# Optimization experiments

Hardware: AMD Instinct MI355X
Metric: run time of the kernel (lower is better)

Reference implementation:

```python
import jax
import jax.numpy as jnp
from jax import lax
import numpy as np

D_MODEL = 2048
BATCH = 8
SEQ = 2048
DEPTH = 2

N_A_LAYERS = DEPTH // 2
N_B_LAYERS = DEPTH - N_A_LAYERS

DEEPNORM_ALPHA = (2 * DEPTH) ** 0.25
DEEPNORM_BETA = (8 * DEPTH) ** -0.25
LN_EPS = 1e-5
MACARON_WEIGHT = 0.5

D_FF = ((8 * D_MODEL // 3 + 255) // 256) * 256

RET_HEADS = 8
RET_QK_DIM = D_MODEL // RET_HEADS
RET_V_DIM = 2 * D_MODEL // RET_HEADS
RET_CHUNK = 128
RET_ROPE_BASE = 10000.0

NSA_HEADS = 16
NSA_KV_GROUPS = 4
NSA_HEAD_DIM = D_MODEL // NSA_HEADS
NSA_HEADS_PER_GROUP = NSA_HEADS // NSA_KV_GROUPS
CMP_BLOCK = 32
CMP_STRIDE = 16
CMP_HIDDEN = 4 * NSA_HEAD_DIM
SLC_BLOCK = 64
SLC_TOP = 8
WINDOW = 512
NSA_QUERY_BLOCK = 64
FORCE_BONUS = 1e4

ROPE_THETA = 500000.0
ROPE_DIMS = NSA_HEAD_DIM // 4

NEG_INF = -1e30


def layer_norm(x, g, b):
    xf = x.astype(jnp.float32)
    mu = jnp.mean(xf, axis=-1, keepdims=True)
    var = jnp.mean(jnp.square(xf - mu), axis=-1, keepdims=True)
    return ((xf - mu) * lax.rsqrt(var + LN_EPS) * g.astype(jnp.float32) + b.astype(jnp.float32)).astype(x.dtype)


def swiglu(x, w_in, w_out):
    a, u = jnp.split(x @ w_in, 2, axis=-1)
    return (jax.nn.silu(a) * u) @ w_out


def rotary(x, pos, rot_dims, theta):
    half = rot_dims // 2
    inv_freq = jnp.power(jnp.float32(theta), -jnp.arange(half, dtype=jnp.float32) / half)
    ang = pos.astype(jnp.float32)[:, None] * inv_freq[None, :]
    cos, sin = jnp.cos(ang), jnp.sin(ang)
    xf = x.astype(jnp.float32)
    x1, x2 = xf[..., :half], xf[..., half:rot_dims]
    out = jnp.concatenate([x1 * cos - x2 * sin, x2 * cos + x1 * sin, xf[..., rot_dims:]], axis=-1)
    return out.astype(x.dtype)


def retention(x, w_in, gn_g, gn_b, w_out):
    bsz, t_len, _ = x.shape
    h, dk, dv = RET_HEADS, RET_QK_DIM, RET_V_DIM
    proj = x @ w_in
    q, k, v, g = jnp.split(proj, [h * dk, 2 * h * dk, 2 * h * dk + h * dv], axis=-1)
    heads = lambda t, d: t.reshape(bsz, t_len, h, d).transpose(0, 2, 1, 3)
    pos = jnp.arange(t_len)
    q = rotary(heads(q, dk), pos, dk, RET_ROPE_BASE).astype(jnp.float32)
    k = rotary(heads(k, dk), pos, dk, RET_ROPE_BASE).astype(jnp.float32) * (dk ** -0.5)
    v = heads(v, dv).astype(jnp.float32)

    log_gamma = jnp.log(1.0 - jnp.power(2.0, -5.0 - jnp.arange(h, dtype=jnp.float32)))
    c = RET_CHUNK
    n_chunks = t_len // c
    idx = jnp.arange(c, dtype=jnp.float32)
    diff = idx[:, None] - idx[None, :]
    decay_inner = jnp.where(diff >= 0, jnp.exp(log_gamma[:, None, None] * jnp.maximum(diff, 0.0)), 0.0)
    xi = jnp.exp(log_gamma[:, None] * (idx + 1.0))[..., None]
    zeta = jnp.exp(log_gamma[:, None] * (c - 1.0 - idx))[..., None]
    gamma_c = jnp.exp(log_gamma * c)[:, None, None]

    chunk = lambda t: t.reshape(bsz, h, n_chunks, c, t.shape[-1]).transpose(2, 0, 1, 3, 4)

    def step(state, inp):
        qi, ki, vi = inp
        s = jnp.einsum('bhnd,bhmd->bhnm', qi, ki) * decay_inner
        inner = jnp.einsum('bhnm,bhmv->bhnv', s, vi)
        cross = jnp.einsum('bhnd,bhdv->bhnv', qi, state) * xi
        new_state = jnp.einsum('bhmd,bhmv->bhdv', ki * zeta, vi) + gamma_c * state
        return new_state, inner + cross

    state0 = jnp.zeros((bsz, h, dk, dv), jnp.float32)
    _, out = lax.scan(step, state0, (chunk(q), chunk(k), chunk(v)))
    out = out.transpose(1, 0, 3, 2, 4).reshape(bsz, t_len, h, dv)
    mu = jnp.mean(out, axis=-1, keepdims=True)
    var = jnp.mean(jnp.square(out - mu), axis=-1, keepdims=True)
    gn = (out - mu) * lax.rsqrt(var + LN_EPS)
    gn = gn.reshape(bsz, t_len, h * dv) * gn_g.astype(jnp.float32) + gn_b.astype(jnp.float32)
    y = jax.nn.silu(g.astype(jnp.float32)) * gn
    return y.astype(x.dtype) @ w_out


def nsa_shared_kv(h, kv_w, cmp_pos, cmp_w1, cmp_b1, cmp_w2):
    bsz, t_len, _ = h.shape
    g, hd = NSA_KV_GROUPS, NSA_HEAD_DIM
    kv = (h @ kv_w).reshape(bsz, t_len, 6, g, hd).transpose(2, 0, 3, 1, 4)
    n_cmp = (t_len - CMP_BLOCK) // CMP_STRIDE + 1
    blk = jnp.arange(n_cmp)[:, None] * CMP_STRIDE + jnp.arange(CMP_BLOCK)[None, :]
    blocks = kv[0:2][:, :, :, blk, :] + cmp_pos[:, None, None, None]
    flat = blocks.reshape(2, bsz, g, n_cmp, CMP_BLOCK * hd)
    hid = jax.nn.gelu(jnp.einsum('cbgnf,cfe->cbgne', flat, cmp_w1) + cmp_b1[:, None, None, None])
    comp = jnp.einsum('cbgne,ced->cbgnd', hid, cmp_w2)
    pos = jnp.arange(t_len)
    cmp_end = jnp.arange(n_cmp) * CMP_STRIDE + CMP_BLOCK - 1
    k_cmp = rotary(comp[0], cmp_end, ROPE_DIMS, ROPE_THETA)
    v_cmp = comp[1]
    k_slc = rotary(kv[2], pos, ROPE_DIMS, ROPE_THETA)
    k_win = rotary(kv[4], pos, ROPE_DIMS, ROPE_THETA)
    return (k_cmp, v_cmp, k_slc, kv[3], k_win, kv[5])


def overlap_matrix(t_len):
    n_cmp = (t_len - CMP_BLOCK) // CMP_STRIDE + 1
    n_slc = t_len // SLC_BLOCK
    cs = np.arange(n_cmp)[:, None] * CMP_STRIDE
    ss = np.arange(n_slc)[None, :] * SLC_BLOCK
    return jnp.asarray(((cs < ss + SLC_BLOCK) & (cs + CMP_BLOCK > ss)).astype(np.float32))


def nsa_attention(x, kvs, w_in, w_out):
    k_cmp, v_cmp, k_slc, v_slc, k_win, v_win = kvs
    bsz, t_len, _ = x.shape
    h, g, hg, hd = NSA_HEADS, NSA_KV_GROUPS, NSA_HEADS_PER_GROUP, NSA_HEAD_DIM
    proj = x @ w_in
    q = proj[..., :h * hd].reshape(bsz, t_len, g, hg, hd).transpose(0, 2, 3, 1, 4)
    gates = jax.nn.sigmoid(proj[..., h * hd:].astype(jnp.float32)).reshape(bsz, t_len, g, hg, 3).transpose(0, 2, 3, 1, 4)
    pos = jnp.arange(t_len)
    q = rotary(q, pos, ROPE_DIMS, ROPE_THETA) * (hd ** -0.5)

    n_cmp = k_cmp.shape[2]
    cmp_end = jnp.arange(n_cmp) * CMP_STRIDE + CMP_BLOCK - 1
    cmp_mask = cmp_end[None, :] <= pos[:, None]
    has_cmp = jnp.any(cmp_mask, axis=-1).astype(jnp.float32)[:, None]
    s_cmp = jnp.einsum('bgitd,bgnd->bgitn', q, k_cmp).astype(jnp.float32)
    p_cmp = jax.nn.softmax(jnp.where(cmp_mask, s_cmp, NEG_INF), axis=-1) * has_cmp
    o_cmp = jnp.einsum('bgitn,bgnd->bgitd', p_cmp.astype(v_cmp.dtype), v_cmp)

    n_slc = t_len // SLC_BLOCK
    top = min(SLC_TOP, n_slc)
    p_slc = jnp.einsum('bgitn,nj->bgtj', p_cmp, overlap_matrix(t_len))
    blk_ids = jnp.arange(n_slc)
    cur = pos // SLC_BLOCK
    valid = (blk_ids * SLC_BLOCK)[None, :] <= pos[:, None]
    forced = (blk_ids[None, :] == 0) | (blk_ids[None, :] == cur[:, None]) | (blk_ids[None, :] == cur[:, None] - 1)
    score = jnp.where(valid, p_slc + jnp.where(forced, FORCE_BONUS, 0.0), -1.0)
    _, sel_idx = lax.top_k(score, top)

    k_slc_blk = k_slc.reshape(bsz, g, n_slc, SLC_BLOCK, hd)
    v_slc_blk = v_slc.reshape(bsz, g, n_slc, SLC_BLOCK, hd)
    pad = ((0, 0), (0, 0), (WINDOW, 0), (0, 0))
    k_win_pad = jnp.pad(k_win, pad)
    v_win_pad = jnp.pad(v_win, pad)
    qb_len = NSA_QUERY_BLOCK
    n_qb = t_len // qb_len
    gather = jax.vmap(jax.vmap(lambda kb, ib: kb[ib]))

    def block_fn(qb):
        s0 = qb * qb_len
        q_b = lax.dynamic_slice_in_dim(q, s0, qb_len, axis=3)
        t_b = s0 + jnp.arange(qb_len)
        idx_b = lax.dynamic_slice_in_dim(sel_idx, s0, qb_len, axis=2)
        kg = gather(k_slc_blk, idx_b).reshape(bsz, g, qb_len, top * SLC_BLOCK, hd)
        vg = gather(v_slc_blk, idx_b).reshape(bsz, g, qb_len, top * SLC_BLOCK, hd)
        tok = (idx_b[..., None] * SLC_BLOCK + jnp.arange(SLC_BLOCK)).reshape(bsz, g, qb_len, top * SLC_BLOCK)
        m_slc = tok <= t_b[:, None]
        s = jnp.einsum('bgiqd,bgqkd->bgiqk', q_b, kg).astype(jnp.float32)
        p = jax.nn.softmax(jnp.where(m_slc[:, :, None], s, NEG_INF), axis=-1)
        o_s = jnp.einsum('bgiqk,bgqkd->bgiqd', p.astype(vg.dtype), vg)
        kw = lax.dynamic_slice_in_dim(k_win_pad, s0, WINDOW + qb_len, axis=2)
        vw = lax.dynamic_slice_in_dim(v_win_pad, s0, WINDOW + qb_len, axis=2)
        kpos = s0 - WINDOW + jnp.arange(WINDOW + qb_len)
        m_win = (kpos[None, :] >= 0) & (kpos[None, :] <= t_b[:, None]) & (kpos[None, :] > t_b[:, None] - WINDOW)
        sw = jnp.einsum('bgiqd,bgkd->bgiqk', q_b, kw).astype(jnp.float32)
        pw = jax.nn.softmax(jnp.where(m_win, sw, NEG_INF), axis=-1)
        o_w = jnp.einsum('bgiqk,bgkd->bgiqd', pw.astype(vw.dtype), vw)
        return o_s, o_w

    o_slc, o_win = lax.map(block_fn, jnp.arange(n_qb))
    o_slc = jnp.moveaxis(o_slc, 0, 3).reshape(bsz, g, hg, t_len, hd)
    o_win = jnp.moveaxis(o_win, 0, 3).reshape(bsz, g, hg, t_len, hd)

    o = gates[..., 0:1] * o_cmp + gates[..., 1:2] * o_slc + gates[..., 2:3] * o_win
    o = o.astype(x.dtype).transpose(0, 3, 1, 2, 4).reshape(bsz, t_len, h * hd)
    return o @ w_out


def setup_inputs(seed: int = 0) -> dict:
    key = jax.random.key(seed)
    ks = jax.random.split(key, 24)
    f32 = jnp.float32

    def w(k, shape, fan_in, scale=1.0):
        return jax.random.normal(k, shape, f32) * (scale * fan_in ** -0.5)

    ret_cols = 2 * RET_HEADS * RET_QK_DIM + 2 * RET_HEADS * RET_V_DIM
    nsa_cols = NSA_HEADS * NSA_HEAD_DIM + 3 * NSA_HEADS
    return {
        "x": jax.random.normal(ks[0], (BATCH, SEQ, D_MODEL), f32),
        "ln_g": 1.0 + 0.02 * jax.random.normal(ks[1], (DEPTH, 3, D_MODEL), f32),
        "ln_b": 0.02 * jax.random.normal(ks[2], (DEPTH, 3, D_MODEL), f32),
        "ffn1_w_in": w(ks[3], (DEPTH, D_MODEL, 2 * D_FF), D_MODEL),
        "ffn1_w_out": w(ks[4], (DEPTH, D_FF, D_MODEL), D_FF, DEEPNORM_BETA),
        "ffn2_w_in": w(ks[5], (DEPTH, D_MODEL, 2 * D_FF), D_MODEL),
        "ffn2_w_out": w(ks[6], (DEPTH, D_FF, D_MODEL), D_FF, DEEPNORM_BETA),
        "ret_w_in": w(ks[7], (N_A_LAYERS, D_MODEL, ret_cols), D_MODEL),
        "ret_gn_g": 1.0 + 0.02 * jax.random.normal(ks[8], (N_A_LAYERS, RET_HEADS * RET_V_DIM), f32),
# ... rest of the reference not shown
```

## Files before the change

kernel.hip:

```cpp
#include <hip/hip_runtime.h>
#include <hip/hip_cooperative_groups.h>
#include <cstdint>
#include <cstdio>
namespace cg = cooperative_groups;

#define LAS __attribute__((address_space(3)))
typedef unsigned short bf16_t;
typedef short bf16x8 __attribute__((ext_vector_type(8)));
typedef short s16x4 __attribute__((ext_vector_type(4)));
typedef float f32x4 __attribute__((ext_vector_type(4)));
typedef float f32x16 __attribute__((ext_vector_type(16)));
typedef unsigned u32x4 __attribute__((ext_vector_type(4)));
typedef unsigned u32x2 __attribute__((ext_vector_type(2)));
typedef LAS unsigned char* ldsp;

constexpr int BATCH = 8, T = 2048, D = 2048, M = BATCH * T, FF = 5632;
constexpr int RETC = 12288;
constexpr int KVC = 3072, NQC = 2304;
constexpr float ALPHA = 1.41421356237f, LN_EPS = 1e-5f;
constexpr float QSCALE = 0.08838834764831845f * 1.4426950408889634f;
constexpr int RC = 64;

constexpr size_t MiB = 1u << 20;
constexpr size_t W_FFN1_IN = 0;
constexpr size_t W_FFN1_OUT = W_FFN1_IN + (size_t)2 * FF * D * 2;
constexpr size_t W_FFN2_IN = W_FFN1_OUT + (size_t)D * FF * 2;
constexpr size_t W_FFN2_OUT = W_FFN2_IN + (size_t)2 * FF * D * 2;
constexpr size_t W_X0 = W_FFN2_OUT + (size_t)D * FF * 2;
constexpr size_t W_RET_IN = W_X0;
constexpr size_t W_RET_OUT = W_RET_IN + (size_t)RETC * D * 2;
constexpr size_t W_KV = W_RET_OUT + (size_t)D * 4096 * 2;
constexpr size_t W_CMP1 = W_KV + (size_t)KVC * D * 2;
constexpr size_t W_END0 = W_CMP1 + (size_t)1024 * 4096 * 2;
constexpr size_t W_NSA_Q = W_X0;
constexpr size_t W_NSA_OUT = W_NSA_Q + (size_t)NQC * D * 2;
constexpr size_t WS_XB = 216 * MiB;
constexpr size_t WS_KV = 280 * MiB;
constexpr size_t WS_R = 376 * MiB;
constexpr size_t WS_KC = 760 * MiB, WS_VC = 761 * MiB;
constexpr size_t WS_ROPE_R = 762 * MiB;
constexpr size_t WS_ROPE_N = 764 * MiB;
constexpr size_t WS_CNT = 765 * MiB;
constexpr size_t WS_XBUF = 766 * MiB;
static_assert(W_END0 <= WS_XB, "weights region");
constexpr size_t R_H = 0;
constexpr size_t R_ACMP = 0;
constexpr size_t R_HC = 64 * MiB;
constexpr size_t R_QN = 0;
constexpr size_t R_O = 72 * MiB;

constexpr int LDS_BYTES = 143360;

__device__ __forceinline__ int opaque_tid() { int t = threadIdx.x; asm volatile("" : "+v"(t)); return t; }
__device__ __forceinline__ int rfl(int v) { return __builtin_amdgcn_readfirstlane(v); }
__device__ __forceinline__ unsigned f2bf(float f) { unsigned u = __builtin_bit_cast(unsigned, f); return (u + 0x7fffu + ((u >> 16) & 1u)) >> 16; }
__device__ __forceinline__ unsigned pk2(float lo, float hi) { unsigned r; asm volatile("v_cvt_pk_bf16_f32 %0, %1, %2" : "=v"(r) : "v"(lo), "v"(hi)); return r; }
__device__ __forceinline__ float bf2f(unsigned short b) { return __builtin_bit_cast(float, (unsigned)b << 16); }
__device__ __forceinline__ float bflo(unsigned w) { return __builtin_bit_cast(float, w << 16); }
__device__ __forceinline__ float bfhi(unsigned w) { return __builtin_bit_cast(float, w & 0xffff0000u); }
__device__ __forceinline__ float ex2(float x) { return __builtin_amdgcn_exp2f(x); }
__device__ __forceinline__ float siluf(float a) { return a * __builtin_amdgcn_rcpf(1.f + ex2(-1.4426950408889634f * a)); }
__device__ __forceinline__ float sigmf(float a) { return __builtin_amdgcn_rcpf(1.f + ex2(-1.4426950408889634f * a)); }
__device__ __forceinline__ float gelu_tanh(float x) {
    const float u = 0.7978845608028654f * (x + 0.044715f * x * x * x);
    const float e = ex2(2.8853900817779268f * u);
    const float th = 1.f - 2.f * __builtin_amdgcn_rcpf(e + 1.f);
    return 0.5f * x * (1.f + th);
}
__device__ __forceinline__ float wave_sum(float v) {
#pragma unroll
    for (int o = 1; o < 64; o <<= 1) v += __shfl_xor(v, o);
    return v;
}
__device__ __forceinline__ f32x4 mfma16(bf16x8 a, bf16x8 b, f32x4 c) { return __builtin_amdgcn_mfma_f32_16x16x32_bf16(a, b, c, 0, 0, 0); }
__device__ __forceinline__ f32x16 mfma32(bf16x8 a, bf16x8 b, f32x16 c) { return __builtin_amdgcn_mfma_f32_32x32x16_bf16(a, b, c, 0, 0, 0); }
typedef short v4i16_t __attribute__((ext_vector_type(4)));
__device__ __forceinline__ s16x4 trrd(ldsp p) { return __builtin_bit_cast(s16x4, __builtin_amdgcn_ds_read_tr16_b64_v4i16((LAS v4i16_t*)p)); }
__device__ __forceinline__ bf16x8 cat8(s16x4 lo, s16x4 hi) { return (bf16x8){lo[0], lo[1], lo[2], lo[3], hi[0], hi[1], hi[2], hi[3]}; }
__device__ __forceinline__ int vcu_of() { const int G = gridDim.x, bx = blockIdx.x; return (G % 8 == 0) ? (bx % 8) * (G / 8) + bx / 8 : bx; }

namespace pg8 {
constexpr int BM = 256, BK = 64, HALF = 128, HTB = HALF * BK * 2, STAGE_BYTES = 8 * HTB, NXCD = 8, WGM = 8;
__host__ __device__ __forceinline__ int lds_byte(int r, int c) { const int st = (r >> 4) * 2 + (c >> 5), rr = r & 15, cc = c & 31, ob = rr * 64 + cc * 2; return st * 1024 + (ob ^ (((ob >> 9) & 1) << 5)); }
__host__ __device__ __forceinline__ void stage_rc(int b, int& R, int& C) { const int st = b / 1024, sb = b % 1024, swz = sb ^ (((sb >> 9) & 1) << 5); R = (st >> 1) * 16 + swz / 64; C = (st & 1) * 32 + (swz % 64) / 2; }
__host__ __device__ __forceinline__ int perm32(int rho) { const int n = rho >> 4, i = rho & 15; return 8 * (i >> 2) + 4 * n + (i & 3); }
struct Unit { int pm, pn; };
struct Gemm { const bf16_t* A; const bf16_t* Bt; int M, N, K, lda; };
struct StaticOrder {
    int nM, nN, nwg, G, c;
    __device__ void init(int M_, int N_, int G_, int c_) { nM = M_ / BM; nN = N_ / BM; nwg = nM * nN; G = G_; c = c_; }
    __device__ bool next(int i, Unit& u) const {
        const long L = (long)i * G + c; if (L >= nwg) return false;
        int wgid = (int)L; { const int q = nwg / NXCD, r = nwg % NXCD, xcd = wgid % NXCD, off = wgid / NXCD; wgid = (xcd < r ? xcd * (q + 1) : r * (q + 1) + (xcd - r) * q) + off; }
        const int nig = WGM * nN, gid = wgid / nig, fm = gid * WGM, gsz = (nM - fm) < WGM ? (nM - fm) : WGM;
        u.pm = fm + ((wgid % nig) % gsz); u.pn = (wgid % nig) / gsz; return true;
    }
};
struct CmpOrder {
    int G, c;
    __device__ bool next(int i, Unit& u) const { const int L = i * G + c; if (L >= 64) return false; const int cc = L >> 5, r = L & 31; u.pm = cc * 16 + (r >> 1); u.pn = cc * 2 + (r & 1); return true; }
};

enum { EPI_SWIGLU = 0, EPI_RESID = 1, EPI_RET = 2, EPI_KV = 3, EPI_NSAQ = 4, EPI_CMP1 = 5 };
template <int MODE> struct Epi {
    static constexpr bool PERM = (MODE == EPI_SWIGLU || MODE == EPI_RET || MODE == EPI_CMP1);
    void* out; const float* src; int ldc; float alpha, beta; const float* tcos; const float* tsin;
    __device__ __forceinline__ void operator()(f32x4 (&acc)[2][2][4][2], const Unit& u, int wr, int wc, int fr, int fq) const {
        if constexpr (MODE == EPI_SWIGLU) {
            bf16_t* O = (bf16_t*)out; const int col0 = u.pn * 128 + wc * 32 + 8 * fq;
#pragma unroll
            for (int ai = 0; ai < 2; ++ai)
#pragma unroll
                for (int m = 0; m < 4; ++m) {
                    const int row = u.pm * BM + ai * HALF + wr * 64 + m * 16 + fr;
                    const f32x4 a0 = acc[ai][0][m][0], a1 = acc[ai][0][m][1], u0 = acc[ai][1][m][0], u1 = acc[ai][1][m][1];
                    u32x4 w; w.x = pk2(siluf(a0[0]) * u0[0], siluf(a0[1]) * u0[1]); w.y = pk2(siluf(a0[2]) * u0[2], siluf(a0[3]) * u0[3]);
                    w.z = pk2(siluf(a1[0]) * u1[0], siluf(a1[1]) * u1[1]); w.w = pk2(siluf(a1[2]) * u1[2], siluf(a1[3]) * u1[3]);
                    *(u32x4*)(O + (size_t)row * ldc + col0) = w;
                }
        } else if constexpr (MODE == EPI_RESID) {
            float* Y = (float*)out; const int col0 = u.pn * BM + wc * 32 + 4 * fq;
#pragma unroll
            for (int ai = 0; ai < 2; ++ai)
#pragma unroll
                for (int m = 0; m < 4; ++m) {
                    const int row = u.pm * BM + ai * HALF + wr * 64 + m * 16 + fr; const size_t off = (size_t)row * ldc + col0;
#pragma unroll
                    for (int bj = 0; bj < 2; ++bj)
#pragma unroll
                        for (int n = 0; n < 2; ++n) { const f32x4 x = *(const f32x4*)(src + off + bj * HALF + n * 16); *(f32x4*)(Y + off + bj * HALF + n * 16) = x * alpha + acc[ai][bj][m][n] * beta; }
                    asm volatile("" ::: "memory");
                }
        } else if constexpr (MODE == EPI_RET) {
            bf16_t* O = (bf16_t*)out; const int colw = wc * 32 + 8 * fq;
            if (u.pn < 16) {
                const bool isk = u.pn >= 8; const int hh = u.pn & 7; const float l2g = __builtin_log2f(1.f - ex2(-5.f - (float)hh));
#pragma unroll
                for (int ai = 0; ai < 2; ++ai)
#pragma unroll
                    for (int m = 0; m < 4; ++m) {
                        const int row = u.pm * BM + ai * HALF + wr * 64 + m * 16 + fr, pos = row & (T - 1);
                        const float sc = isk ? 0.0625f * ex2(l2g * (float)(RC - 1 - (pos & (RC - 1)))) : 1.f;
                        f32x4 o1[2], o2[2];
#pragma unroll
                        for (int n = 0; n < 2; ++n) { const f32x4 cs = *(const f32x4*)(tcos + pos * 128 + colw + 4 * n), sn = *(const f32x4*)(tsin + pos * 128 + colw + 4 * n);
                            const f32x4 x1 = acc[ai][0][m][n], x2 = acc[ai][1][m][n]; o1[n] = (x1 * cs - x2 * sn) * sc; o2[n] = (x2 * cs + x1 * sn) * sc; }
                        bf16_t* rp = O + (size_t)row * ldc + u.pn * BM + colw;
                        u32x4 w; w.x = pk2(o1[0][0], o1[0][1]); w.y = pk2(o1[0][2], o1[0][3]); w.z = pk2(o1[1][0], o1[1][1]); w.w = pk2(o1[1][2], o1[1][3]); *(u32x4*)rp = w;
                        w.x = pk2(o2[0][0], o2[0][1]); w.y = pk2(o2[0][2], o2[0][3]); w.z = pk2(o2[1][0], o2[1][1]); w.w = pk2(o2[1][2], o2[1][3]); *(u32x4*)(rp + HALF) = w;
                        asm volatile("" ::: "memory");
                    }
            } else {
#pragma unroll
                for (int ai = 0; ai < 2; ++ai)
#pragma unroll
                    for (int m = 0; m < 4; ++m) {
                        const int row = u.pm * BM + ai * HALF + wr * 64 + m * 16 + fr; bf16_t* rp = O + (size_t)row * ldc + u.pn * BM + colw;
#pragma unroll
                        for (int bj = 0; bj < 2; ++bj) { const f32x4 v0 = acc[ai][bj][m][0], v1 = acc[ai][bj][m][1]; u32x4 w; w.x = pk2(v0[0], v0[1]); w.y = pk2(v0[2], v0[3]); w.z = pk2(v1[0], v1[1]); w.w = pk2(v1[2], v1[3]); *(u32x4*)(rp + bj * HALF) = w; }
                    }
            }
        } else if constexpr (MODE == EPI_KV || MODE == EPI_NSAQ) {
            bf16_t* O = (bf16_t*)out;
            bool rope; float sc = 1.f;
            if constexpr (MODE == EPI_KV) { const int cidx = u.pn >> 1; rope = (cidx == 2 || cidx == 4) && wc == 0; }
            else { rope = (u.pn < 8) && wc == 0; sc = (u.pn < 8) ? alpha : 1.f; }
#pragma unroll
            for (int ai = 0; ai < 2; ++ai)
#pragma unroll
                for (int m = 0; m < 4; ++m) {
                    const int row = u.pm * BM + ai * HALF + wr * 64 + m * 16 + fr, pos = row & (T - 1);
                    f32x4 cs = (f32x4){1.f, 1.f, 1.f, 1.f}, sn = (f32x4){0.f, 0.f, 0.f, 0.f};
                    if (rope) { cs = *(const f32x4*)(tcos + pos * 16 + 4 * fq); sn = *(const f32x4*)(tsin + pos * 16 + 4 * fq); }
                    bf16_t* rp = O + (size_t)row * ldc + u.pn * BM + wc * 32 + 4 * fq;
#pragma unroll
                    for (int bj = 0; bj < 2; ++bj) { const f32x4 x1 = acc[ai][bj][m][0], x2 = acc[ai][bj][m][1];
                        const f32x4 o1 = (x1 * cs - x2 * sn) * sc, o2 = (x2 * cs + x1 * sn) * sc;
                        u32x2 w; w.x = pk2(o1[0], o1[1]); w.y = pk2(o1[2], o1[3]); *(u32x2*)(rp + bj * HALF) = w;
                        w.x = pk2(o2[0], o2[1]); w.y = pk2(o2[2], o2[3]); *(u32x2*)(rp + bj * HALF + 16) = w; }
                    asm volatile("" ::: "memory");
                }
        } else {
            bf16_t* O = (bf16_t*)out; const int colw = wc * 32 + 8 * fq;
#pragma unroll
            for (int ai = 0; ai < 2; ++ai)
#pragma unroll
                for (int m = 0; m < 4; ++m) {
                    const int row = u.pm * BM + ai * HALF + wr * 64 + m * 16 + fr; bf16_t* rp = O + (size_t)row * ldc + (u.pn & 1) * BM + colw;
#pragma unroll
                    for (int bj = 0; bj < 2; ++bj) { const float* bp = src + u.pn * BM + bj * HALF + colw; const f32x4 b0 = *(const f32x4*)bp, b1 = *(const f32x4*)(bp + 4);
                        const f32x4 v0 = acc[ai][bj][m][0] + b0, v1 = acc[ai][bj][m][1] + b1; u32x4 w;
                        w.x = pk2(gelu_tanh(v0[0]), gelu_tanh(v0[1])); w.y = pk2(gelu_tanh(v0[2]), gelu_tanh(v0[3])); w.z = pk2(gelu_tanh(v1[0]), gelu_tanh(v1[1])); w.w = pk2(gelu_tanh(v1[2]), gelu_tanh(v1[3]));
                        *(u32x4*)(rp + bj * HALF) = w; }
                    asm volatile("" ::: "memory");
                }
// ... 420 lines not shown
        for (int sx = 0; sx < 2; ++sx) {
            u32x4 pw; pw.x = pk2(s[kb][8 * sx + 0], s[kb][8 * sx + 1]); pw.y = pk2(s[kb][8 * sx + 2], s[kb][8 * sx + 3]); pw.z = pk2(s[kb][8 * sx + 4], s[kb][8 * sx + 5]); pw.w = pk2(s[kb][8 * sx + 6], s[kb][8 * sx + 7]);
            const bf16x8 pf = __builtin_bit_cast(bf16x8, pw);
            const int kbase = 32 * kb + 16 * sx + 4 * h5;
#pragma unroll
            for (int d = 0; d < 4; ++d) { const int cb = 32 * d + 16 * gi + 4 * tp;
                const s16x4 lo4 = trrd(Vt + (kbase + tq) * KSTR + cb * 2), hi4 = trrd(Vt + (kbase + 8 + tq) * KSTR + cb * 2);
                Oc[d] = mfma32(cat8(lo4, hi4), pf, Oc[d]); }
            __builtin_amdgcn_sched_barrier(0);
        }
}

__device__ __forceinline__ void nsa_phase(ldsp lds, const bf16_t* Qn, const bf16_t* KV, const bf16_t* Kc, const bf16_t* Vc, bf16_t* O) {
    const int tid = opaque_tid(), lane = tid & 63, w = rfl(tid >> 6), ql = lane & 31, h5 = lane >> 5;
    ldsp Kt = lds, Vt = lds + 128 * KSTR; LAS float* PS = (LAS float*)(lds + 256 * KSTR); LAS unsigned* SEL = (LAS unsigned*)(lds + 256 * KSTR + 32768); LAS unsigned* UNI = SEL + 64;
    const int G = gridDim.x, vcu = vcu_of();
    const int hh = w >> 1, th = w & 1, tqi = 32 * th + ql;
    for (int uu = vcu; uu < 1024; uu += G) {
        const int v8 = uu % 256, rnd = uu / 256; const int bg = v8 >> 3, s8 = v8 & 7; const int qb = rnd == 0 ? s8 : rnd == 1 ? 15 - s8 : rnd == 2 ? 16 + s8 : 31 - s8;
        const int b = bg >> 2, g = bg & 3;
        const int t = 64 * qb + tqi; const size_t row = (size_t)b * T + t;
        const bf16_t* qp = Qn + row * NQC + (4 * g + hh) * 128;
        bf16x8 qf[8];
#pragma unroll
        for (int ks = 0; ks < 8; ++ks) qf[ks] = *(const bf16x8*)(qp + 16 * ks + 8 * h5);
        float gate[3];
#pragma unroll
        for (int i = 0; i < 3; ++i) gate[i] = sigmf(bf2f(Qn[row * NQC + 2048 + (4 * g + hh) * 3 + i]));
        unsigned Oa[4][8];
        __syncthreads();
        load_tile64(Kt, Kc + (size_t)bg * 128 * 128, 128, tid); load_tile64(Kt + 64 * KSTR, Kc + (size_t)bg * 128 * 128 + 64 * 128, 128, tid);
        load_tile64(Vt, Vc + (size_t)bg * 128 * 128, 128, tid); load_tile64(Vt + 64 * KSTR, Vc + (size_t)bg * 128 * 128 + 64 * 128, 128, tid);
        if (tid == 0) UNI[0] = 0u;
        __syncthreads();
        {
            f32x16 s[4]; float mx = -1e30f;
            const int nlim = min(126, (t - 31) >> 4) - 4 * h5;
#pragma unroll
            for (int kb = 0; kb < 4; ++kb) { s[kb] = (f32x16){};
#pragma unroll
                for (int ks = 0; ks < 8; ++ks) { const bf16x8 a = *(const LAS bf16x8*)(Kt + (32 * kb + ql) * KSTR + (16 * ks + 8 * h5) * 2); s[kb] = mfma32(a, qf[ks], s[kb]); }
#pragma unroll
                for (int r = 0; r < 16; ++r) { const int cn = 32 * kb + (r & 3) + 8 * (r >> 2); const bool v = cn <= nlim; s[kb][r] = v ? s[kb][r] : -1e30f; mx = fmaxf(mx, s[kb][r]); } }
            mx = fmaxf(mx, __shfl_xor(mx, 32));
            float ps = 0.f;
#pragma unroll
            for (int kb = 0; kb < 4; ++kb)
#pragma unroll
                for (int r = 0; r < 16; ++r) { const float p = s[kb][r] > -1e29f ? ex2(s[kb][r] - mx) : 0.f; s[kb][r] = p; ps += p; }
            ps += __shfl_xor(ps, 32);
            const float inv = ps > 0.f ? 1.f / ps : 0.f;
            float Gs[16], Es[16];
#pragma unroll
            for (int kb = 0; kb < 4; ++kb)
#pragma unroll
                for (int rr = 0; rr < 4; ++rr) { float a0 = s[kb][4 * rr] * inv, a1 = s[kb][4 * rr + 1] * inv, a2 = s[kb][4 * rr + 2] * inv, a3 = s[kb][4 * rr + 3] * inv;
                    s[kb][4 * rr] = a0; s[kb][4 * rr + 1] = a1; s[kb][4 * rr + 2] = a2; s[kb][4 * rr + 3] = a3; Gs[kb * 4 + rr] = (a0 + a1) + (a2 + a3); Es[kb * 4 + rr] = a3; }
            float prevE = 0.f;
#pragma unroll
            for (int idx = 0; idx < 16; ++idx) { const float ep = __shfl_xor(Es[idx], 32); const float val = Gs[idx] + (h5 ? ep : prevE); prevE = ep;
                const int j = 8 * (idx >> 2) + 2 * (idx & 3) + h5; PS[(hh * 64 + tqi) * 32 + j] = val; }
            f32x16 Oc[4];
#pragma unroll
            for (int d = 0; d < 4; ++d) Oc[d] = (f32x16){};
            const int li = lane & 15, tq = li >> 2, tp = li & 3, gi = (lane >> 4) & 1;
#pragma unroll
            for (int kb = 0; kb < 4; ++kb)
#pragma unroll
                for (int sx = 0; sx < 2; ++sx) {
                    u32x4 pw; pw.x = pk2(s[kb][8 * sx + 0], s[kb][8 * sx + 1]); pw.y = pk2(s[kb][8 * sx + 2], s[kb][8 * sx + 3]); pw.z = pk2(s[kb][8 * sx + 4], s[kb][8 * sx + 5]); pw.w = pk2(s[kb][8 * sx + 6], s[kb][8 * sx + 7]);
                    const bf16x8 pf = __builtin_bit_cast(bf16x8, pw); const int kbase = 32 * kb + 16 * sx + 4 * h5;
#pragma unroll
                    for (int d = 0; d < 4; ++d) { const int cb = 32 * d + 16 * gi + 4 * tp;
                        const s16x4 lo4 = trrd(Vt + (kbase + tq) * KSTR + cb * 2), hi4 = trrd(Vt + (kbase + 8 + tq) * KSTR + cb * 2);
                        Oc[d] = mfma32(cat8(lo4, hi4), pf, Oc[d]); }
                    __builtin_amdgcn_sched_barrier(0);
                }
#pragma unroll
            for (int d = 0; d < 4; ++d)
#pragma unroll
                for (int r = 0; r < 8; ++r) Oa[d][r] = pk2(Oc[d][2 * r] * gate[0], Oc[d][2 * r + 1] * gate[0]);
        }
        __syncthreads();
        if (tid < 64) {
            float sc[32];
#pragma unroll
            for (int j = 0; j < 32; ++j) sc[j] = (PS[(0 * 64 + tid) * 32 + j] + PS[(1 * 64 + tid) * 32 + j]) + (PS[(2 * 64 + tid) * 32 + j] + PS[(3 * 64 + tid) * 32 + j]);
            const int cur = qb; unsigned sel = 1u | (1u << cur) | (cur > 0 ? (1u << (cur - 1)) : 0u);
            const int need = 8 - __builtin_popcount(sel);
#pragma unroll
            for (int it = 0; it < 5; ++it) if (it < need) { float best = -1.f; int bj = -1;
#pragma unroll
                for (int j = 1; j < 32; ++j) { const bool ok = (j <= cur - 2) && !((sel >> j) & 1u); if (ok && sc[j] > best) { best = sc[j]; bj = j; } }
                if (bj >= 0) sel |= 1u << bj; }
            SEL[tid] = sel; atomicOr((unsigned*)UNI, sel);
        }
        __syncthreads();
        const unsigned mysel = SEL[tqi], uni = UNI[0];
        {
            float mrow = -1e30f, lrow = 0.f; f32x16 Oc[4];
#pragma unroll
            for (int d = 0; d < 4; ++d) Oc[d] = (f32x16){};
            const bf16_t* kvb = KV + (size_t)b * T * KVC + g * 128;
            unsigned rem = uni & (0xffffffffu >> (31 - qb));
            int j = __builtin_ctz(rem); rem &= rem - 1u;
            TileRegs tr; tile_gload(tr, kvb + (size_t)(64 * j) * KVC + 2 * 512, kvb + (size_t)(64 * j) * KVC + 3 * 512, KVC, tid);
            for (;;) {
                __syncthreads();
                tile_lstore(Kt, Vt, tr, tid);
                __syncthreads();
                int jn = -1;
                if (rem) { jn = __builtin_ctz(rem); rem &= rem - 1u; tile_gload(tr, kvb + (size_t)(64 * jn) * KVC + 2 * 512, kvb + (size_t)(64 * jn) * KVC + 3 * 512, KVC, tid); }
                attn_step(Kt, Vt, qf, mrow, lrow, Oc, 64 * j, t, -1, ((mysel >> j) & 1u) != 0u, ql, h5, lane);
                if (jn < 0) break;
                j = jn;
            }
            lrow += __shfl_xor(lrow, 32); const float sc = gate[1] / lrow;
#pragma unroll
            for (int d = 0; d < 4; ++d)
#pragma unroll
                for (int r = 0; r < 8; ++r) Oa[d][r] = pk2(bflo(Oa[d][r]) + Oc[d][2 * r] * sc, bfhi(Oa[d][r]) + Oc[d][2 * r + 1] * sc);
        }
        {
            float mrow = -1e30f, lrow = 0.f; f32x16 Oc[4];
#pragma unroll
            for (int d = 0; d < 4; ++d) Oc[d] = (f32x16){};
            const bf16_t* kvb = KV + (size_t)b * T * KVC + g * 128;
            int j = (qb > 8 ? qb - 8 : 0);
            TileRegs tr; tile_gload(tr, kvb + (size_t)(64 * j) * KVC + 4 * 512, kvb + (size_t)(64 * j) * KVC + 5 * 512, KVC, tid);
            for (;;) {
                __syncthreads();
                tile_lstore(Kt, Vt, tr, tid);
                __syncthreads();
                const int jn = j + 1;
                if (jn <= qb) tile_gload(tr, kvb + (size_t)(64 * jn) * KVC + 4 * 512, kvb + (size_t)(64 * jn) * KVC + 5 * 512, KVC, tid);
                attn_step(Kt, Vt, qf, mrow, lrow, Oc, 64 * j, t, t - 512, true, ql, h5, lane);
                if (jn > qb) break;
                j = jn;
            }
            lrow += __shfl_xor(lrow, 32); const float sc = gate[2] / lrow;
            bf16_t* op = O + row * D + (4 * g + hh) * 128 + 4 * h5;
#pragma unroll
            for (int d = 0; d < 4; ++d)
#pragma unroll
                for (int rr = 0; rr < 4; ++rr) { u32x2 wv;
                    wv.x = pk2(bflo(Oa[d][2 * rr]) + Oc[d][4 * rr] * sc, bfhi(Oa[d][2 * rr]) + Oc[d][4 * rr + 1] * sc);
                    wv.y = pk2(bflo(Oa[d][2 * rr + 1]) + Oc[d][4 * rr + 2] * sc, bfhi(Oa[d][2 * rr + 1]) + Oc[d][4 * rr + 3] * sc);
                    *(u32x2*)(op + 32 * d + 8 * rr) = wv; }
        }
    }
    __syncthreads();
}

#ifndef COSF
#define COSF cosf
#define SINF sinf
#endif
#ifndef GMASK
#define GMASK 0xffff
#endif
constexpr int NPHASE = 26;
typedef const __attribute__((address_space(4))) Params* cparams_t;
__device__ __forceinline__ cparams_t kparams() { const __attribute__((address_space(4))) void* q = (const __attribute__((address_space(4))) void*)__builtin_amdgcn_kernarg_segment_ptr(); asm volatile("" : "+s"(q)); return (cparams_t)q; }
#define PHASE_BEGIN if (lo <= ph && ph < hi) { cparams_t pp = kparams(); unsigned char* ws = pp->ws; bf16_t* Xb = (bf16_t*)(ws + WS_XB); bf16_t* KVb = (bf16_t*)(ws + WS_KV); bf16_t* R = (bf16_t*)(ws + WS_R); bf16_t* Hb = (bf16_t*)(ws + WS_R + R_H); \
    float* rcos = (float*)(ws + WS_ROPE_R); float* rsin = rcos + 2048 * 128; float* ncos = (float*)(ws + WS_ROPE_N); float* nsin = ncos + 2048 * 16; (void)Xb; (void)KVb; (void)R; (void)Hb; (void)rcos; (void)rsin; (void)ncos; (void)nsin;
#define PHASE_END } if (lo <= ph && ph + 1 < hi) grid.sync(); ++ph;

template <int layer> __device__ __forceinline__ void run_layer(ldsp lds, cg::grid_group& grid, const int lo, const int hi, int& ph, const int G) {
        PHASE_BEGIN
            pg8::Gemm g{Xb, (const bf16_t*)(ws + W_FFN1_IN), M, 2 * FF, D, D}; pg8::StaticOrder S; S.init(M, 2 * FF, G, (int)blockIdx.x);
            pg8::Epi<pg8::EPI_SWIGLU> E{Hb, nullptr, FF, 0.f, 0.f, nullptr, nullptr};
            if (GMASK & (1 << 0)) pg8::gemm_phase(lds, g, S, E);
        PHASE_END
        PHASE_BEGIN
            pg8::Gemm g{Hb, (const bf16_t*)(ws + W_FFN1_OUT), M, D, FF, FF}; pg8::LnOrder S{vcu_of()};
            pg8::EpiLN E{pp->out, layer == 0 ? pp->x : pp->out, Xb, pp->ln_g + (layer * 3 + 0) * D, pp->ln_b + (layer * 3 + 0) * D, ALPHA, 0.5f, (unsigned long long*)(ws + WS_XBUF), (unsigned*)(ws + WS_CNT) + (layer * 3 + 0) * 4096, lds + 131072, G == 256 ? 1 : 0};
            pg8::gemm_phase(lds, g, S, E);
        PHASE_END
        if constexpr (layer == 0) {
            PHASE_BEGIN
                pg8::Gemm g{Xb, (const bf16_t*)(ws + W_RET_IN), M, RETC, D, D}; pg8::StaticOrder S; S.init(M, RETC, G, (int)blockIdx.x);
                pg8::Epi<pg8::EPI_RET> E{R, nullptr, RETC, 0.f, 0.f, rcos, rsin};
                if (GMASK & (1 << 2)) pg8::gemm_phase(lds, g, S, E);
            PHASE_END
            PHASE_BEGIN
#ifndef SKIP_RET
                ret_phase(lds, R);
#endif
            PHASE_END
            PHASE_BEGIN
                gn_phase(R, pp->gn_g, pp->gn_b);
            PHASE_END
            PHASE_BEGIN
                pg8::Gemm g{R + 8192, (const bf16_t*)(ws + W_RET_OUT), M, D, 4096, RETC}; pg8::LnOrder S{vcu_of()};
            pg8::EpiLN E{pp->out, pp->out, Xb, pp->ln_g + (layer * 3 + 1) * D, pp->ln_b + (layer * 3 + 1) * D, ALPHA, 1.0f, (unsigned long long*)(ws + WS_XBUF), (unsigned*)(ws + WS_CNT) + (layer * 3 + 1) * 4096, lds + 131072, G == 256 ? 1 : 0};
            pg8::gemm_phase(lds, g, S, E);
            PHASE_END
        } else {
            PHASE_BEGIN
                pg8::Gemm g{Xb, (const bf16_t*)(ws + W_NSA_Q), M, NQC, D, D}; pg8::StaticOrder S; S.init(M, NQC, G, (int)blockIdx.x);
                pg8::Epi<pg8::EPI_NSAQ> E{(bf16_t*)(ws + WS_R + R_QN), nullptr, NQC, QSCALE, 0.f, ncos, nsin};
                if (GMASK & (1 << 4)) pg8::gemm_phase(lds, g, S, E);
            PHASE_END
            PHASE_BEGIN
#ifndef SKIP_NSA
                nsa_phase(lds, (const bf16_t*)(ws + WS_R + R_QN), KVb, (const bf16_t*)(ws + WS_KC), (const bf16_t*)(ws + WS_VC), (bf16_t*)(ws + WS_R + R_O));
#endif
            PHASE_END
            PHASE_BEGIN
                pg8::Gemm g{(const bf16_t*)(ws + WS_R + R_O), (const bf16_t*)(ws + W_NSA_OUT), M, D, D, D}; pg8::LnOrder S{vcu_of()};
            pg8::EpiLN E{pp->out, pp->out, Xb, pp->ln_g + (layer * 3 + 1) * D, pp->ln_b + (layer * 3 + 1) * D, ALPHA, 1.0f, (unsigned long long*)(ws + WS_XBUF), (unsigned*)(ws + WS_CNT) + (layer * 3 + 1) * 4096, lds + 131072, G == 256 ? 1 : 0};
            pg8::gemm_phase(lds, g, S, E);
            PHASE_END
        }
        PHASE_BEGIN
            pg8::Gemm g{Xb, (const bf16_t*)(ws + W_FFN2_IN), M, 2 * FF, D, D}; pg8::StaticOrder S; S.init(M, 2 * FF, G, (int)blockIdx.x);
            pg8::Epi<pg8::EPI_SWIGLU> E{Hb, nullptr, FF, 0.f, 0.f, nullptr, nullptr};
            if (GMASK & (1 << 6)) pg8::gemm_phase(lds, g, S, E);
        PHASE_END
        PHASE_BEGIN
            pg8::Gemm g{Hb, (const bf16_t*)(ws + W_FFN2_OUT), M, D, FF, FF}; pg8::LnOrder S{vcu_of()};
            pg8::EpiLN E{pp->out, pp->out, Xb, pp->ln_g + (layer * 3 + 2) * D, pp->ln_b + (layer * 3 + 2) * D, ALPHA, 0.5f, (unsigned long long*)(ws + WS_XBUF), (unsigned*)(ws + WS_CNT) + (layer * 3 + 2) * 4096, lds + 131072, G == 256 ? 1 : 0};
            pg8::gemm_phase(lds, g, S, E);
        PHASE_END
        if constexpr (layer == 0) {
            PHASE_BEGIN
                pg8::Gemm g{Xb, (const bf16_t*)(ws + W_KV), M, KVC, D, D}; pg8::StaticOrder S; S.init(M, KVC, G, (int)blockIdx.x);
                pg8::Epi<pg8::EPI_KV> E{KVb, nullptr, KVC, 1.f, 0.f, ncos, nsin};
                if (GMASK & (1 << 8)) pg8::gemm_phase(lds, g, S, E);
            PHASE_END
            PHASE_BEGIN
                cmp_gather_phase(KVb, pp->cmp_pos, (bf16_t*)(ws + WS_R + R_ACMP));
            PHASE_END
            PHASE_BEGIN
                if (blockIdx.x < 64) {
                pg8::Gemm g{(const bf16_t*)(ws + WS_R + R_ACMP), (const bf16_t*)(ws + W_CMP1), 8192, 1024, 4096, 4096}; pg8::CmpOrder S{G, (int)blockIdx.x};
                pg8::Epi<pg8::EPI_CMP1> E{(bf16_t*)(ws + WS_R + R_HC), pp->cmp_b1, 512, 0.f, 0.f, nullptr, nullptr};
                pg8::gemm_phase(lds, g, S, E);
                } else {
                const int gw = ((int)blockIdx.x - 64) * 8 + rfl((int)threadIdx.x >> 6), NGW = (G - 64) * 8;
                convert_part(lds, pp->ffn1_in + (size_t)D * 2 * FF, D, 2 * FF, 2 * FF, 1, (bf16_t*)(ws + W_FFN1_IN), gw, NGW);
                convert_part(lds, pp->ffn1_out + (size_t)FF * D, FF, D, D, 0, (bf16_t*)(ws + W_FFN1_OUT), gw, NGW);
                convert_part(lds, pp->ffn2_in + (size_t)D * 2 * FF, D, 2 * FF, 2 * FF, 1, (bf16_t*)(ws + W_FFN2_IN), gw, NGW);
                convert_part(lds, pp->ffn2_out + (size_t)FF * D, FF, D, D, 0, (bf16_t*)(ws + W_FFN2_OUT), gw, NGW);
                convert_part(lds, pp->nsa_q, D, 2096, NQC, 0, (bf16_t*)(ws + W_NSA_Q), gw, NGW);
                convert_part(lds, pp->nsa_out, D, D, D, 0, (bf16_t*)(ws + W_NSA_OUT), gw, NGW);
                }
            PHASE_END
            PHASE_BEGIN
                cmp2_phase((const bf16_t*)(ws + WS_R + R_HC), pp->cmp_w2, ncos, nsin, (bf16_t*)(ws + WS_KC), (bf16_t*)(ws + WS_VC));
            PHASE_END
        }
    }

__global__ void __launch_bounds__(512, 2) yoco_fwd(Params p) {
    extern __shared__ __attribute__((aligned(16))) unsigned char lds_raw[];
    ldsp lds = (ldsp)lds_raw;
    cg::grid_group grid = cg::this_grid();
    const int G = gridDim.x;
    const int lo = p.ph_lo, hi = p.ph_hi;
    int ph = 0;
    PHASE_BEGIN
        convert_one(lds, pp->ffn1_in, D, 2 * FF, 2 * FF, 1, (bf16_t*)(ws + W_FFN1_IN));
        convert_one(lds, pp->ffn1_out, FF, D, D, 0, (bf16_t*)(ws + W_FFN1_OUT));
        convert_one(lds, pp->ffn2_in, D, 2 * FF, 2 * FF, 1, (bf16_t*)(ws + W_FFN2_IN));
        convert_one(lds, pp->ffn2_out, FF, D, D, 0, (bf16_t*)(ws + W_FFN2_OUT));
        convert_one(lds, pp->ret_in, D, RETC, RETC, 0, (bf16_t*)(ws + W_RET_IN));
        convert_one(lds, pp->ret_out, 4096, D, D, 0, (bf16_t*)(ws + W_RET_OUT));
        convert_one(lds, pp->kv_w, D, KVC, KVC, 0, (bf16_t*)(ws + W_KV));
        convert_one(lds, pp->cmp_w1, 4096, 512, 512, 0, (bf16_t*)(ws + W_CMP1));
        convert_one(lds, pp->cmp_w1 + (size_t)4096 * 512, 4096, 512, 512, 0, (bf16_t*)(ws + W_CMP1) + (size_t)512 * 4096);
        const size_t gt = (size_t)blockIdx.x * 512 + threadIdx.x, NT = (size_t)G * 512;
        for (size_t i = gt; i < (size_t)6 * 4096; i += NT) ((unsigned*)(ws + WS_CNT))[i] = 0u;
        for (size_t i = gt; i < (size_t)2048 * 128; i += NT) { const int pos = (int)(i >> 7), f = (int)(i & 127); const float inv = powf(10000.f, -(float)f / 128.f); const float ang = (float)pos * inv; rcos[i] = COSF(ang); rsin[i] = SINF(ang); }
        for (size_t i = gt; i < (size_t)2048 * 16; i += NT) { const int pos = (int)(i >> 4), f = (int)(i & 15); const float inv = powf(500000.f, -(float)f / 16.f); const float ang = (float)pos * inv; ncos[i] = COSF(ang); nsin[i] = SINF(ang); }
        for (size_t i = gt; i < (size_t)M * D / 8; i += NT) { const f32x4 a = *(const f32x4*)(pp->x + i * 8), b2 = *(const f32x4*)(pp->x + i * 8 + 4); u32x4 w; w.x = pk2(a[0], a[1]); w.y = pk2(a[2], a[3]); w.z = pk2(b2[0], b2[1]); w.w = pk2(b2[2], b2[3]); *(u32x4*)(Xb + i * 8) = w; }
    PHASE_END

    run_layer<0>(lds, grid, lo, hi, ph, G);
    run_layer<1>(lds, grid, lo, hi, ph, G);
#undef PHASE_BEGIN
#undef PHASE_END
}

#ifndef N_LAUNCH_MODE
#define N_LAUNCH_MODE 1
#endif
extern "C" void kernel_launch(void* const* d_in, const int* in_sizes, int n_in, void* d_out, int out_size, void* d_ws, size_t ws_size, hipStream_t stream) {
    static int inited = 0;
    if (!inited) { (void)hipFuncSetAttribute((const void*)yoco_fwd, hipFuncAttributeMaxDynamicSharedMemorySize, LDS_BYTES); inited = 1; }
    Params p{};
    p.x = (const float*)d_in[0]; p.ln_g = (const float*)d_in[1]; p.ln_b = (const float*)d_in[2];
    p.ffn1_in = (const float*)d_in[3]; p.ffn1_out = (const float*)d_in[4]; p.ffn2_in = (const float*)d_in[5]; p.ffn2_out = (const float*)d_in[6];
    p.ret_in = (const float*)d_in[7]; p.gn_g = (const float*)d_in[8]; p.gn_b = (const float*)d_in[9]; p.ret_out = (const float*)d_in[10];
    p.kv_w = (const float*)d_in[11]; p.cmp_pos = (const float*)d_in[12]; p.cmp_w1 = (const float*)d_in[13]; p.cmp_b1 = (const float*)d_in[14]; p.cmp_w2 = (const float*)d_in[15];
    p.nsa_q = (const float*)d_in[16]; p.nsa_out = (const float*)d_in[17];
    p.out = (float*)d_out; p.ws = (unsigned char*)d_ws;
#if N_LAUNCH_MODE == 1
    p.ph_lo = 0; p.ph_hi = 64;
    void* args[] = {&p};
    hipError_t e = hipLaunchCooperativeKernel((const void*)yoco_fwd, dim3(256), dim3(512), args, LDS_BYTES, stream);
    if (e != hipSuccess) fprintf(stderr, "cooperative launch failed: %s\n", hipGetErrorString(e));
#else
    for (int ph = 0; ph < 32; ++ph) { p.ph_lo = ph; p.ph_hi = ph + 1; hipLaunchKernelGGL(yoco_fwd, dim3(256), dim3(512), LDS_BYTES, stream, p); }
#endif
}
```

Before: 6.954 ms.

## Replace cooperative grid.sync with hierarchical per-XCD atomic barrier

```diff
diff --git a/kernel.hip b/kernel.hip
--- a/kernel.hip
+++ b/kernel.hip
@@ -41,6 +41,7 @@
 constexpr size_t WS_ROPE_R = 762 * MiB;
 constexpr size_t WS_ROPE_N = 764 * MiB;
 constexpr size_t WS_CNT = 765 * MiB;
+constexpr size_t WS_BAR = 765 * MiB + 512 * 1024;
 constexpr size_t WS_XBUF = 766 * MiB;
 static_assert(W_END0 <= WS_XB, "weights region");
 constexpr size_t R_H = 0;
@@ -767,6 +768,67 @@
     __syncthreads();
 }
 
+#define XB_TMO      128
+#define XB_XCNT(j)  (256  + 64 * (j))
+#define XB_XSUB(j)  (1280 + 64 * (j))
+#define XB_XGEN(j)  (2304 + 64 * (j))
+#define XB_TOP      3328
+#define XB_TOPGEN   3392
+#define XCD_BAR_WORDS 3456
+#define XB_SPIN_CAP (1u << 18)
+__device__ __forceinline__ unsigned xb_ld(unsigned* p)              { return __hip_atomic_load(p, __ATOMIC_RELAXED, __HIP_MEMORY_SCOPE_AGENT); }
+__device__ __forceinline__ unsigned xb_add(unsigned* p, unsigned v) { return __hip_atomic_fetch_add(p, v, __ATOMIC_RELAXED, __HIP_MEMORY_SCOPE_AGENT); }
+__device__ __forceinline__ unsigned xb_xcc_id() { return (unsigned)__builtin_amdgcn_s_getreg((3 << 11) | 20) & 0xFu; }
+#define XB_SPIN(cond, bar) do { unsigned _sp = 0; while (cond) { __builtin_amdgcn_s_sleep(1); \
+    if ((++_sp & 255u) == 0u) { if (xb_ld(&(bar)[XB_TMO])) break; if (_sp > XB_SPIN_CAP) { atomicAdd(&(bar)[XB_TMO], 1u); break; } } } } while (0)
+struct XcdBarrier { unsigned* bar; unsigned x; volatile LAS unsigned* st; };
+__device__ __forceinline__ XcdBarrier xcd_barrier_post(unsigned* bar, volatile LAS unsigned* st) {
+    XcdBarrier b; b.bar = bar; b.x = xb_xcc_id(); b.st = st;
+    if (threadIdx.x == 0) (void)xb_add(&bar[XB_XCNT(b.x)], 1u);
+    return b;
+}
+__device__ __forceinline__ void xcd_barrier_complete(unsigned* bar, unsigned x, unsigned& nloc, unsigned& nx) {
+    const unsigned G = gridDim.x * gridDim.y * gridDim.z;
+    unsigned sum, cnt, mine, sp = 0u;
+    for (;;) {
+        sum = 0u; cnt = 0u; mine = 0u;
+#pragma unroll
+        for (unsigned j = 0; j < 16; ++j) { const unsigned c = xb_ld(&bar[XB_XCNT(j)]); sum += c; cnt += (c > 0u) ? 1u : 0u; mine = (j == x) ? c : mine; }
+        if (sum == G) break;
+        __builtin_amdgcn_s_sleep(1);
+        if ((++sp & 255u) == 0u) { if (xb_ld(&bar[XB_TMO])) break; if (sp > XB_SPIN_CAP) { atomicAdd(&bar[XB_TMO], 1u); break; } }
+    }
+    nloc = mine > 0u ? mine : 1u; nx = cnt > 0u ? cnt : 1u;
+}
+__device__ __forceinline__ void xcd_barrier(const XcdBarrier& b) {
+    asm volatile("s_waitcnt vmcnt(0)" ::: "memory");
+    __syncthreads();
+    if (threadIdx.x == 0) {
+        unsigned* bar = b.bar;
+        __builtin_amdgcn_s_waitcnt(0);
+        unsigned nloc = b.st[0], nx = b.st[1];
+        if (nloc == 0u) { xcd_barrier_complete(bar, b.x, nloc, nx); b.st[0] = nloc; b.st[1] = nx; }
+        const unsigned old = xb_add(&bar[XB_XSUB(b.x)], 1u);
+        const unsigned gen = old / nloc;
+        if (old + 1u == (gen + 1u) * nloc) {
+            __builtin_amdgcn_fence(__ATOMIC_RELEASE, "agent");
+            asm volatile("s_waitcnt vmcnt(0)" ::: "memory");
+            const unsigned og = xb_add(&bar[XB_TOP], 1u);
+            const unsigned tg = og / nx;
+            if (og + 1u == (tg + 1u) * nx) xb_add(&bar[XB_TOPGEN], 1u);
+            else XB_SPIN(xb_ld(&bar[XB_TOPGEN]) == tg, bar);
+            __builtin_amdgcn_fence(__ATOMIC_ACQUIRE, "agent");
+            xb_add(&bar[XB_XGEN(b.x)], 1u);
+            asm volatile("s_waitcnt vmcnt(0)" ::: "memory");
+        } else {
+            XB_SPIN(xb_ld(&bar[XB_XGEN(b.x)]) == gen, bar);
+            __builtin_amdgcn_fence(__ATOMIC_ACQUIRE, "agent");
+            asm volatile("s_waitcnt vmcnt(0)" ::: "memory");
+        }
+    }
+    __syncthreads();
+}
+
 #ifndef COSF
 #define COSF cosf
 #define SINF sinf
@@ -779,9 +841,9 @@
 __device__ __forceinline__ cparams_t kparams() { const __attribute__((address_space(4))) void* q = (const __attribute__((address_space(4))) void*)__builtin_amdgcn_kernarg_segment_ptr(); asm volatile("" : "+s"(q)); return (cparams_t)q; }
 #define PHASE_BEGIN if (lo <= ph && ph < hi) { cparams_t pp = kparams(); unsigned char* ws = pp->ws; bf16_t* Xb = (bf16_t*)(ws + WS_XB); bf16_t* KVb = (bf16_t*)(ws + WS_KV); bf16_t* R = (bf16_t*)(ws + WS_R); bf16_t* Hb = (bf16_t*)(ws + WS_R + R_H); \
     float* rcos = (float*)(ws + WS_ROPE_R); float* rsin = rcos + 2048 * 128; float* ncos = (float*)(ws + WS_ROPE_N); float* nsin = ncos + 2048 * 16; (void)Xb; (void)KVb; (void)R; (void)Hb; (void)rcos; (void)rsin; (void)ncos; (void)nsin;
-#define PHASE_END } if (lo <= ph && ph + 1 < hi) grid.sync(); ++ph;
-
-template <int layer> __device__ __forceinline__ void run_layer(ldsp lds, cg::grid_group& grid, const int lo, const int hi, int& ph, const int G) {
+#define PHASE_END } if (lo <= ph && ph + 1 < hi) xcd_barrier(bar); ++ph;
+
+template <int layer> __device__ __forceinline__ void run_layer(ldsp lds, const XcdBarrier& bar, const int lo, const int hi, int& ph, const int G) {
         PHASE_BEGIN
             pg8::Gemm g{Xb, (const bf16_t*)(ws + W_FFN1_IN), M, 2 * FF, D, D}; pg8::StaticOrder S; S.init(M, 2 * FF, G, (int)blockIdx.x);
             pg8::Epi<pg8::EPI_SWIGLU> E{Hb, nullptr, FF, 0.f, 0.f, nullptr, nullptr};
@@ -872,10 +934,13 @@
     extern __shared__ __attribute__((aligned(16))) unsigned char lds_raw[];
     ldsp lds = (ldsp)lds_raw;
     cg::grid_group grid = cg::this_grid();
+    if (threadIdx.x < 2) ((volatile LAS unsigned*)(lds + 131072 + 10240 + 64))[threadIdx.x] = 0u;
+    __syncthreads();
     const int G = gridDim.x;
     const int lo = p.ph_lo, hi = p.ph_hi;
     int ph = 0;
-    PHASE_BEGIN
+    {   cparams_t pp = kparams(); unsigned char* ws = pp->ws; bf16_t* Xb = (bf16_t*)(ws + WS_XB);
+        float* rcos = (float*)(ws + WS_ROPE_R); float* rsin = rcos + 2048 * 128; float* ncos = (float*)(ws + WS_ROPE_N); float* nsin = ncos + 2048 * 16;
         convert_one(lds, pp->ffn1_in, D, 2 * FF, 2 * FF, 1, (bf16_t*)(ws + W_FFN1_IN));
         convert_one(lds, pp->ffn1_out, FF, D, D, 0, (bf16_t*)(ws + W_FFN1_OUT));
         convert_one(lds, pp->ffn2_in, D, 2 * FF, 2 * FF, 1, (bf16_t*)(ws + W_FFN2_IN));
@@ -887,13 +952,17 @@
         convert_one(lds, pp->cmp_w1 + (size_t)4096 * 512, 4096, 512, 512, 0, (bf16_t*)(ws + W_CMP1) + (size_t)512 * 4096);
         const size_t gt = (size_t)blockIdx.x * 512 + threadIdx.x, NT = (size_t)G * 512;
         for (size_t i = gt; i < (size_t)6 * 4096; i += NT) ((unsigned*)(ws + WS_CNT))[i] = 0u;
+        for (size_t i = gt; i < (size_t)XCD_BAR_WORDS; i += NT) ((unsigned*)(ws + WS_BAR))[i] = 0u;
         for (size_t i = gt; i < (size_t)2048 * 128; i += NT) { const int pos = (int)(i >> 7), f = (int)(i & 127); const float inv = powf(10000.f, -(float)f / 128.f); const float ang = (float)pos * inv; rcos[i] = COSF(ang); rsin[i] = SINF(ang); }
         for (size_t i = gt; i < (size_t)2048 * 16; i += NT) { const int pos = (int)(i >> 4), f = (int)(i & 15); const float inv = powf(500000.f, -(float)f / 16.f); const float ang = (float)pos * inv; ncos[i] = COSF(ang); nsin[i] = SINF(ang); }
         for (size_t i = gt; i < (size_t)M * D / 8; i += NT) { const f32x4 a = *(const f32x4*)(pp->x + i * 8), b2 = *(const f32x4*)(pp->x + i * 8 + 4); u32x4 w; w.x = pk2(a[0], a[1]); w.y = pk2(a[2], a[3]); w.z = pk2(b2[0], b2[1]); w.w = pk2(b2[2], b2[3]); *(u32x4*)(Xb + i * 8) = w; }
-    PHASE_END
-
-    run_layer<0>(lds, grid, lo, hi, ph, G);
-    run_layer<1>(lds, grid, lo, hi, ph, G);
+    }
+    grid.sync();
+    ++ph;
+    const XcdBarrier bar = xcd_barrier_post((unsigned*)(kparams()->ws + WS_BAR), (volatile LAS unsigned*)(lds + 131072 + 10240 + 64));
+
+    run_layer<0>(lds, bar, lo, hi, ph, G);
+    run_layer<1>(lds, bar, lo, hi, ph, G);
 #undef PHASE_BEGIN
 #undef PHASE_END
 }
@@ -911,12 +980,8 @@
     p.kv_w = (const float*)d_in[11]; p.cmp_pos = (const float*)d_in[12]; p.cmp_w1 = (const float*)d_in[13]; p.cmp_b1 = (const float*)d_in[14]; p.cmp_w2 = (const float*)d_in[15];
     p.nsa_q = (const float*)d_in[16]; p.nsa_out = (const float*)d_in[17];
     p.out = (float*)d_out; p.ws = (unsigned char*)d_ws;
-#if N_LAUNCH_MODE == 1
     p.ph_lo = 0; p.ph_hi = 64;
     void* args[] = {&p};
     hipError_t e = hipLaunchCooperativeKernel((const void*)yoco_fwd, dim3(256), dim3(512), args, LDS_BYTES, stream);
     if (e != hipSuccess) fprintf(stderr, "cooperative launch failed: %s\n", hipGetErrorString(e));
-#else
-    for (int ph = 0; ph < 32; ++ph) { p.ph_lo = ph; p.ph_hi = ph + 1; hipLaunchKernelGGL(yoco_fwd, dim3(256), dim3(512), LDS_BYTES, stream, p); }
-#endif
-}
+}
```

After: 6.672 ms. -4.1%, faster.
